# Kernel tuning notes

Measured on AMD Instinct MI355X. Metric: run time of the kernel, lower is better.

## Reference

```python
import jax, jax.numpy as jnp
from jax import lax

D_MODEL = 1024
BATCH = 16
SEQ = 2048
DEPTH = 1

GRID_W = 64
CTX_LEN = 256
EPS = 1e-6
N_MOD = 9
D_FF = 2816
HEAD_DIM = 64
N_Q_HEADS = 8
N_KV_HEADS = 2
GROUP = N_Q_HEADS // N_KV_HEADS
ATT_WIDTH = N_Q_HEADS * HEAD_DIM
KV_WIDTH = N_KV_HEADS * HEAD_DIM
Q_BLOCK = 128
ROPE_THETA = 10000.0
ROPE_PAIRS = HEAD_DIM // 4
ATT_SCALE = HEAD_DIM ** -0.5
HG_HEADS = 4
HG_DK = 128
HG_DV = 128
HG_WIDTH = HG_HEADS * HG_DK
HG_VWIDTH = HG_HEADS * HG_DV
HG_SCALE = HG_DK ** -0.5
CHUNK = 64
IN_SPLITS = (ATT_WIDTH, KV_WIDTH, KV_WIDTH, HG_WIDTH, HG_VWIDTH, HG_WIDTH, HG_WIDTH, HG_VWIDTH, D_MODEL, D_MODEL)
D_IN = sum(IN_SPLITS)


def rms_norm(x, gain):
    xf = x.astype(jnp.float32)
    y = xf * lax.rsqrt(jnp.mean(xf * xf, axis=-1, keepdims=True) + EPS)
    return (y * gain.astype(jnp.float32)).astype(x.dtype)


def modulation(cvec, w_mod_l, b_mod_l):
    m = jax.nn.silu(cvec) @ w_mod_l + b_mod_l
    return jnp.split(m[:, None, :], N_MOD, axis=-1)


def pre(h, g_pre, shift, scale):
    return rms_norm(h, g_pre) * (1.0 + scale) + shift


def post(y, g_post, gate):
    return gate * rms_norm(y, g_post)


def swiglu(u, w_gate, w_up, w_down):
    return (jax.nn.silu(u @ w_gate) * (u @ w_up)) @ w_down


def heads(a, d):
    return a.reshape(*a.shape[:-1], -1, d)


def split_in(p):
    out, start = [], 0
    for size in IN_SPLITS:
        out.append(p[..., start:start + size])
        start += size
    return out


def axial_rope(rows):
    row = jnp.repeat(jnp.arange(rows, dtype=jnp.float32), GRID_W)
    col = jnp.tile(jnp.arange(GRID_W, dtype=jnp.float32), rows)
    inv_freq = ROPE_THETA ** (-jnp.arange(ROPE_PAIRS, dtype=jnp.float32) / ROPE_PAIRS)
    ang_r = row[:, None] * inv_freq
    ang_c = col[:, None] * inv_freq
    ang = jnp.concatenate([ang_r, ang_r, ang_c, ang_c], axis=-1)
    return jnp.cos(ang), jnp.sin(ang)


def apply_rope(x, cos, sin):
    xa = x.reshape(*x.shape[:-1], 2, 2, ROPE_PAIRS)
    rot = jnp.stack([-xa[..., 1, :], xa[..., 0, :]], axis=-2).reshape(x.shape)
    return x * cos[:, None, :].astype(x.dtype) + rot * sin[:, None, :].astype(x.dtype)


def gqa_softmax(q, k, v):
    s = jnp.einsum('bqkgd,bskd->bkgqs', q, k).astype(jnp.float32) * ATT_SCALE
    p = jax.nn.softmax(s, axis=-1).astype(v.dtype)
    return jnp.einsum('bkgqs,bskd->bqkgd', p, v)


def latent_attention(q, k, v, k_ctx, v_ctx):
    bsz, t = q.shape[:2]
    k_all = jnp.concatenate([k, k_ctx], axis=1)
    v_all = jnp.concatenate([v, v_ctx], axis=1)
    nb = t // Q_BLOCK
    qb = jnp.moveaxis(q.reshape(bsz, nb, Q_BLOCK, N_KV_HEADS, GROUP, HEAD_DIM), 1, 0)
    o = lax.map(lambda qi: gqa_softmax(qi, k_all, v_all), qb)
    return jnp.moveaxis(o, 0, 1).reshape(bsz, t, ATT_WIDTH)


def att_kv(p, k_gain, cos=None, sin=None):
    k = rms_norm(heads(p[1], HEAD_DIM), k_gain)
    if cos is not None:
        k = apply_rope(k, cos, sin)
    return k, heads(p[2], HEAD_DIM)


def att_q(p, q_gain, cos=None, sin=None):
    q = rms_norm(heads(p[0], HEAD_DIM), q_gain)
    if cos is not None:
        q = apply_rope(q, cos, sin)
    return q.reshape(*q.shape[:2], N_KV_HEADS, GROUP, HEAD_DIM)


def forget_gate(f_raw, lb):
    lbh = lb.reshape(HG_HEADS, HG_DK)
    f = lbh + (1.0 - lbh) * jax.nn.sigmoid(heads(f_raw, HG_DK).astype(jnp.float32))
    return 1.0 - f, jnp.log(f)


def chunk_states(k, v, g, s0):
    bsz, t, h, dk = k.shape
    n = t // CHUNK
    kc = k.reshape(bsz, n, CHUNK, h, dk)
    vc = v.reshape(bsz, n, CHUNK, h, -1)
    b = jnp.cumsum(g.reshape(bsz, n, CHUNK, h, dk), axis=2)
    b_last = b[:, :, -1]
    ds = jnp.einsum('bnshk,bnshv->bnhkv', kc * jnp.exp(b_last[:, :, None] - b), vc)

    def step(s, inp):
        ds_n, dec_n = inp
        return dec_n[..., None] * s + ds_n, s

    s_fin, s_prev = lax.scan(step, s0, (jnp.moveaxis(ds, 1, 0), jnp.moveaxis(jnp.exp(b_last), 1, 0)))
    return jnp.moveaxis(s_prev, 0, 1), s_fin, b


def chunk_output(q, k, v, b, s_prev):
    bsz, t, h, dk = q.shape
    n = t // CHUNK
    qc = q.reshape(bsz, n, CHUNK, h, dk)
    kc = k.reshape(bsz, n, CHUNK, h, dk)
    vc = v.reshape(bsz, n, CHUNK, h, -1)
    b_mid = b[:, :, CHUNK // 2 - 1:CHUNK // 2]
    s = jnp.einsum('bnchk,bnshk->bnhcs', qc * jnp.exp(b - b_mid), kc * jnp.exp(b_mid - b))
    s = jnp.where(jnp.tril(jnp.ones((CHUNK, CHUNK), dtype=bool)), s, 0.0)
    o = (jnp.einsum('bnhcs,bnshv->bnchv', s, vc)
         + jnp.einsum('bnchk,bnhkv->bnchv', qc * jnp.exp(b), s_prev))
    return o.reshape(bsz, t, h, -1)


def hgrn_direction(q_x, v_x, f_x, q_c, v_c, f_c, lb):
    k_x, g_x = forget_gate(f_x, lb)
    k_c, g_c = forget_gate(f_c, lb)
    s0 = jnp.zeros((v_c.shape[0], HG_HEADS, HG_DK, HG_DV), jnp.float32)
    sp_c, sf_c, b_c = chunk_states(k_c, v_c, g_c, s0)
    sp_x, _, b_x = chunk_states(k_x, v_x, g_x, sf_c)
    o_x = chunk_output(q_x, k_x, v_x, b_x, sp_x)
    o_c = chunk_output(q_c, k_c, v_c, b_c, sp_c) if q_c is not None else None
    return o_x, o_c


def hg_query(p):
    return jax.nn.silu(heads(p[3], HG_DK).astype(jnp.float32)) * HG_SCALE


def hg_out(o, g_raw, hg_gain, dtype):
    o = rms_norm(o, hg_gain) * jax.nn.silu(heads(g_raw, HG_DV).astype(jnp.float32))
    return o.reshape(*o.shape[:2], HG_VWIDTH).astype(dtype)


def rev(a):
    return jnp.flip(a, axis=1)


def hgrn_branch(px, pc, lb_l, hg_gain, with_ctx):
    q_x = hg_query(px)
    v_x = heads(px[4], HG_DV).astype(jnp.float32)
    v_c = heads(pc[4], HG_DV).astype(jnp.float32)
    q_c = hg_query(pc) if with_ctx else None
    of_x, of_c = hgrn_direction(q_x, v_x, px[5], q_c, v_c, pc[5], lb_l[0])
    ob_x, ob_c = hgrn_direction(rev(q_x), rev(v_x), rev(px[6]),
                                rev(q_c) if with_ctx else None, rev(v_c), rev(pc[6]), lb_l[1])
    o_x = hg_out(of_x + rev(ob_x), px[7], hg_gain, px[7].dtype)
    o_c = hg_out(of_c + rev(ob_c), pc[7], hg_gain, pc[7].dtype) if with_ctx else None
    return o_x, o_c


def merge(p, o_att, o_hg, w_att_out_l, w_hg_out_l, w_o_l):
    y = jax.nn.sigmoid(p[8]) * (o_att @ w_att_out_l) + jax.nn.sigmoid(p[9]) * (o_hg @ w_hg_out_l)
    return y @ w_o_l


def token_mixer(ux, uc, cos, sin, w_in_l, q_gain, k_gain, lb_l, hg_gain,
                w_att_out_l, w_hg_out_l, w_o_l, with_ctx):
    px = split_in(ux @ w_in_l)
    pc = split_in(uc @ w_in_l)
    k_x, v_x = att_kv(px, k_gain, cos, sin)
    k_c, v_c = att_kv(pc, k_gain)
    o_att_x = latent_attention(att_q(px, q_gain, cos, sin), k_x, v_x, k_c, v_c)
    o_hg_x, o_hg_c = hgrn_branch(px, pc, lb_l, hg_gain, with_ctx)
    y_x = merge(px, o_att_x, o_hg_x, w_att_out_l, w_hg_out_l, w_o_l)
    y_c = None
    if with_ctx:
        q_c = att_q(pc, q_gain)
        o_att_c = gqa_softmax(q_c, k_c, v_c).reshape(*uc.shape[:2], ATT_WIDTH)
        y_c = merge(pc, o_att_c, o_hg_c, w_att_out_l, w_hg_out_l, w_o_l)
    return y_x, y_c


def setup_inputs(seed: int = 0) -> dict:
    key = jax.random.key(seed)
    ks = jax.random.split(key, 20)
    nrm = lambda k, shape, s: jax.random.normal(k, shape, jnp.float32) * s
    gain = lambda k, shape: 1.0 + 0.02 * jax.random.normal(k, shape, jnp.float32)
    return {
        "x": nrm(ks[0], (BATCH, SEQ, D_MODEL), 1.0),
        "c": nrm(ks[1], (BATCH, D_MODEL), 1.0),
        "ctx": nrm(ks[2], (BATCH, CTX_LEN, D_MODEL), 1.0),
        "c_ctx": nrm(ks[3], (D_MODEL,), 1.0),
        "w_mod": nrm(ks[4], (DEPTH, D_MODEL, N_MOD * D_MODEL), 0.5 * D_MODEL ** -0.5),
        "b_mod": nrm(ks[5], (DEPTH, N_MOD * D_MODEL), 0.02),
        "norm_pre": gain(ks[6], (DEPTH, 3, D_MODEL)),
        "norm_post": gain(ks[7], (DEPTH, 3, D_MODEL)),
        "ffn_w_gate": nrm(ks[8], (DEPTH, 2, D_MODEL, D_FF), D_MODEL ** -0.5),
        "ffn_w_up": nrm(ks[9], (DEPTH, 2, D_MODEL, D_FF), D_MODEL ** -0.5),
        "ffn_w_down": nrm(ks[10], (DEPTH, 2, D_FF, D_MODEL), D_FF ** -0.5),
        "w_in": nrm(ks[11], (DEPTH, D_MODEL, D_IN), D_MODEL ** -0.5),
        "q_norm": gain(ks[12], (DEPTH, HEAD_DIM)),
        "k_norm": gain(ks[13], (DEPTH, HEAD_DIM)),
        "hg_lower_bound": nrm(ks[14], (2, DEPTH + 1, HG_WIDTH), 0.1),
        "hg_norm": gain(ks[15], (DEPTH, HG_DV)),
        "w_att_out": nrm(ks[16], (DEPTH, ATT_WIDTH, D_MODEL), ATT_WIDTH ** -0.5),
        "w_hg_out": nrm(ks[17], (DEPTH, HG_VWIDTH, D_MODEL), HG_VWIDTH ** -0.5),
        "w_o": nrm(ks[18], (DEPTH, D_MODEL, D_MODEL), D_MODEL ** -0.5),
    }


def reference(x, c, ctx, c_ctx, w_mod, b_mod, norm_pre, norm_post, ffn_w_gate, ffn_w_up, ffn_w_down,
              w_in, q_norm, k_norm, hg_lower_bound, hg_norm, w_att_out, w_hg_out, w_o):
    t = x.shape[1]
    rows = t // GRID_W
    cos, sin = axial_rope(rows)
    lb_all = jnp.cumsum(jax.nn.softmax(hg_lower_bound.astype(jnp.float32), axis=1), axis=1)
    h_c = ctx
    for l in range(DEPTH):
        last = l == DEPTH - 1
        mx = modulation(c, w_mod[l], b_mod[l])
        mc = modulation(c_ctx[None, :], w_mod[l], b_mod[l])
        ffn1 = lambda h, m: 0.5 * post(swiglu(pre(h, norm_pre[l, 0], m[0], m[1]), ffn_w_gate[l, 0],
                                              ffn_w_up[l, 0], ffn_w_down[l, 0]), norm_post[l, 0], m[2])
        x = x + ffn1(x, mx)
        h_c = h_c + ffn1(h_c, mc)
        ux = pre(x, norm_pre[l, 1], mx[3], mx[4])
        uc = pre(h_c, norm_pre[l, 1], mc[3], mc[4])
        y_x, y_c = token_mixer(ux, uc, cos, sin, w_in[l], q_norm[l], k_norm[l], lb_all[:, l], hg_norm[l],
                               w_att_out[l], w_hg_out[l], w_o[l], with_ctx=not last)
        x = x + post(y_x, norm_post[l, 1], mx[5])
        ffn2 = lambda h, m: 0.5 * post(swiglu(pre(h, norm_pre[l, 2], m[6], m[7]), ffn_w_gate[l, 1],
                                              ffn_w_up[l, 1], ffn_w_down[l, 1]), norm_post[l, 2], m[8])
        if not last:
            h_c = h_c + post(y_c, norm_post[l, 1], mc[5])
            h_c = h_c + ffn2(h_c, mc)
        x = x + ffn2(x, mx)
    return x
```

## Files before the change

kernel.hip:

```cpp
#include <hip/hip_runtime.h>
#include <hip/hip_cooperative_groups.h>
#include <cstdio>
#include <cstdint>
namespace cg = cooperative_groups;
__device__ __forceinline__ int opaque_tid() { int t; asm volatile("v_mov_b32 %0, %1" : "=v"(t) : "v"((int)threadIdx.x)); return t; }
namespace pg8 {
#define PG8_LAS __attribute__((address_space(3)))
typedef unsigned short bf16_t;
typedef short bf16x8 __attribute__((ext_vector_type(8)));
typedef float f32x4 __attribute__((ext_vector_type(4)));
typedef unsigned u32x4 __attribute__((ext_vector_type(4)));
constexpr int BM = 256, BK = 64, HALF = 128, HTB = HALF * BK * 2  , STAGE_BYTES = 8 * HTB, NXCD = 8, WGM = 8;

__host__ __device__ __forceinline__ int lds_byte(int r, int c) { const int st = (r >> 4) * 2 + (c >> 5), rr = r & 15, cc = c & 31, ob = rr * 64 + cc * 2; return st * 1024 + (ob ^ (((ob >> 9) & 1) << 5)); }
__host__ __device__ __forceinline__ void stage_rc(int b, int& R, int& C) { const int st = b / 1024, sb = b % 1024, swz = sb ^ (((sb >> 9) & 1) << 5); R = (st >> 1) * 16 + swz / 64; C = (st & 1) * 32 + (swz % 64) / 2; }
__host__ __device__ __forceinline__ int perm32(int rho) { const int n = rho >> 4, i = rho & 15; return 8 * (i >> 2) + 4 * n + (i & 3); }

struct Unit { int pm, pn; };
struct Gemm { const bf16_t* A; const bf16_t* Bt; int M, N, K; };

struct StaticOrder {
    int nM, nN, nwg, G, c;
    __host__ __device__ void init(int M, int N, int G_, int c_) { nM = M / BM; nN = N / BM; nwg = nM * nN; G = G_; c = c_; }
    __host__ __device__ bool next(int i, Unit& u) const {
// ... 426 lines not shown
                    const size_t r = (size_t)(row0 + ai * 128 + m * 16); const int c = col0 + bj * 128;
                    const u32x4 ga = *(const u32x4*)(P + r * PW + 2560 + c), gb = *(const u32x4*)(P + r * PW + 3584 + c);
                    const float q0 = bflo(ga.x) * __builtin_amdgcn_rcpf(bflo(gb.x)), q1 = bfhi(ga.x) * __builtin_amdgcn_rcpf(bfhi(gb.x));
                    const float q2 = bflo(ga.y) * __builtin_amdgcn_rcpf(bflo(gb.y)), q3 = bfhi(ga.y) * __builtin_amdgcn_rcpf(bfhi(gb.y));
                    const float q4 = bflo(ga.z) * __builtin_amdgcn_rcpf(bflo(gb.z)), q5 = bfhi(ga.z) * __builtin_amdgcn_rcpf(bfhi(gb.z));
                    const float q6 = bflo(ga.w) * __builtin_amdgcn_rcpf(bflo(gb.w)), q7 = bfhi(ga.w) * __builtin_amdgcn_rcpf(bfhi(gb.w));
                    acc[ai][bj][m][0] *= (f32x4){q0, q1, q2, q3}; acc[ai][bj][m][1] *= (f32x4){q4, q5, q6, q7};
                    asm volatile("" ::: "memory");
                }
    }
    __device__ __forceinline__ void operator()(const f32x4 (&acc)[2][2][4][2], const Unit& u, int wr, int wc, int fr, int fq) const {
        const int row0 = u.pm * 256 + wr * 64 + fr, col0 = u.pn * 256 + wc * 32 + 8 * fq;
#pragma unroll
        for (int ai = 0; ai < 2; ++ai)
#pragma unroll
            for (int m = 0; m < 4; ++m)
#pragma unroll
                for (int bj = 0; bj < 2; ++bj) {
                    const size_t r = (size_t)(row0 + ai * 128 + m * 16); const int c = col0 + bj * 128;
                    const u32x4 g = *(const u32x4*)(P + r * PW + 3584 + c);
                    const f32x4 a = acc[ai][bj][m][0], b = acc[ai][bj][m][1];
                    u32x4 w; w.x = pk2(a[0] * bflo(g.x), a[1] * bfhi(g.x)); w.y = pk2(a[2] * bflo(g.y), a[3] * bfhi(g.y)); w.z = pk2(b[0] * bflo(g.z), b[1] * bfhi(g.z)); w.w = pk2(b[2] * bflo(g.w), b[3] * bfhi(g.w));
                    *(u32x4*)(Yo + r * D + c) = w;
                }
    }
};
struct EpiIn {
    static constexpr bool PERM = true, AFTER_DRAIN = false, HAS_MID = false;
    bf16_t* P; bf16_t* Pc; bf16_t* Qn; bf16_t* Kn; bf16_t* Vt; const float* qg; const float* kg; const float* lb; const float* rope;
    __device__ __forceinline__ void operator()(const f32x4 (&acc)[2][2][4][2], const Unit& u, int wr, int wc, int fr, int fq) const {
        const int pn = u.pn; const bool isctx = u.pm >= 128;
        const int row0 = u.pm * 256 + wr * 64 + fr;
        if (pn <= 2) {
            if (pn == 2 && wc >= 2) {
                const int kvh = wc - 2;
#pragma unroll
                for (int ai = 0; ai < 2; ++ai)
#pragma unroll
                    for (int m = 0; m < 4; ++m) {
                        const int row = row0 + ai * 128 + m * 16;
                        int b, key; if (!isctx) { b = row >> 11; key = row & 2047; } else { const int rc = row - TL; b = rc >> 8; key = SEQ + (rc & 255); }
                        bf16_t* base = Vt + (size_t)((b * 2 + kvh) * 64) * NKEY + key;
#pragma unroll
                        for (int bj = 0; bj < 2; ++bj)
#pragma unroll
                            for (int n = 0; n < 2; ++n)
#pragma unroll
                                for (int j = 0; j < 4; j += 2) {
                                    const unsigned w = pk2(acc[ai][bj][m][n][j], acc[ai][bj][m][n][j + 1]);
                                    const int d = 32 * bj + 8 * fq + 4 * n + j;
                                    base[(size_t)d * NKEY] = (bf16_t)(w & 0xffffu); base[(size_t)(d + 1) * NKEY] = (bf16_t)(w >> 16);
                                }
                    }
            } else {
                const bool isk = (pn == 2);
                const float* gain = isk ? kg : qg;
                float gn[2][8];
#pragma unroll
                for (int bj = 0; bj < 2; ++bj)
#pragma unroll
                    for (int e = 0; e < 8; ++e) gn[bj][e] = gain[32 * bj + 8 * fq + e];
                const float osc = isk ? 1.0f : (0.125f * 1.4426950408889634f);
#pragma unroll
                for (int ai = 0; ai < 2; ++ai)
#pragma unroll
                    for (int m = 0; m < 4; ++m) {
                        const int row = row0 + ai * 128 + m * 16;
                        float y[2][8]; float ss = 0.f;
#pragma unroll
                        for (int bj = 0; bj < 2; ++bj)
#pragma unroll
                            for (int n = 0; n < 2; ++n)
#pragma unroll
                                for (int j = 0; j < 4; ++j) { const float v = acc[ai][bj][m][n][j]; y[bj][n * 4 + j] = v; ss += v * v; }
                        ss += __shfl_xor(ss, 16); ss += __shfl_xor(ss, 32);
                        const float rstd = rsqrtf(ss * (1.0f / 64.0f) + EPS);
#pragma unroll
                        for (int bj = 0; bj < 2; ++bj)
#pragma unroll
                            for (int e = 0; e < 8; ++e) y[bj][e] *= rstd * gn[bj][e];
                        if (!isctx) {
                            const int t = row & 2047;
#pragma unroll
                            for (int bj = 0; bj < 2; ++bj) {
                                const int pos = bj ? (t & 63) : (t >> 6);
                                const float* rp = rope + (pos * 16 + 8 * (fq & 1)) * 2;
#pragma unroll
                                for (int e = 0; e < 8; e += 2) {
                                    const f32x4 cs = *(const f32x4*)(rp + e * 2);
                                    const float p0 = __shfl_xor(y[bj][e], 32), p1 = __shfl_xor(y[bj][e + 1], 32);
                                    const float s0 = (fq >> 1) ? p0 : -p0, s1 = (fq >> 1) ? p1 : -p1;
                                    y[bj][e] = y[bj][e] * cs[0] + s0 * cs[1]; y[bj][e + 1] = y[bj][e + 1] * cs[2] + s1 * cs[3];
                                }
                            }
                        }
                        bf16_t* dst;
                        if (!isk) dst = Qn + (size_t)row * 512 + (4 * pn + wc) * 64 + 8 * fq;
                        else { int b, key; if (!isctx) { b = row >> 11; key = row & 2047; } else { const int rc = row - TL; b = rc >> 8; key = SEQ + (rc & 255); }
                               dst = Kn + ((size_t)(b * 2 + wc) * NKEY + key) * 64 + 8 * fq; }
#pragma unroll
                        for (int bj = 0; bj < 2; ++bj) {
                            u32x4 w; w.x = pk2(y[bj][0] * osc, y[bj][1] * osc); w.y = pk2(y[bj][2] * osc, y[bj][3] * osc); w.z = pk2(y[bj][4] * osc, y[bj][5] * osc); w.w = pk2(y[bj][6] * osc, y[bj][7] * osc);
                            *(u32x4*)(dst + 32 * bj) = w;
                        }
                    }
            }
        } else {
            const int cls = (pn <= 4) ? 0 : (pn <= 6) ? 1 : (pn <= 8) ? 2 : (pn <= 10) ? 3 : (pn <= 12) ? 4 : 5;
#pragma unroll
            for (int bj = 0; bj < 2; ++bj) {
                const int c = pn * 256 + bj * 128 + wc * 32 + 8 * fq;
                float lbv[8];
                if (cls == 2 || cls == 3) {
                    const float* lp = lb + (cls == 3 ? 512 : 0) + (c - (cls == 3 ? 2304 : 1792));
#pragma unroll
                    for (int e = 0; e < 8; ++e) lbv[e] = 1.0f - lp[e];
                }
#pragma unroll
                for (int ai = 0; ai < 2; ++ai)
#pragma unroll
                    for (int m = 0; m < 4; ++m) {
                        const int row = row0 + ai * 128 + m * 16;
                        float v[8];
#pragma unroll
                        for (int n = 0; n < 2; ++n)
#pragma unroll
                            for (int j = 0; j < 4; ++j) v[n * 4 + j] = acc[ai][bj][m][n][j];
                        u32x4 w;
                        if (cls == 0) {
#pragma unroll
                            for (int e = 0; e < 8; ++e) v[e] = siluf_(v[e]) * 0.08838834764831845f; }
                        else if (cls == 4) {
#pragma unroll
                            for (int e = 0; e < 8; ++e) v[e] = siluf_(v[e]); }
                        else if (cls == 5) {
#pragma unroll
                            for (int e = 0; e < 8; ++e) v[e] = sigmoidf_(v[e]); }
                        if (cls == 2 || cls == 3) {
#pragma unroll
                            for (int e = 0; e < 8; ++e) v[e] = lbv[e] * sigmoidf_(-v[e]);
                            w.x = pkh2(v[0], v[1]); w.y = pkh2(v[2], v[3]); w.z = pkh2(v[4], v[5]); w.w = pkh2(v[6], v[7]);
                        } else { w.x = pk2(v[0], v[1]); w.y = pk2(v[2], v[3]); w.z = pk2(v[4], v[5]); w.w = pk2(v[6], v[7]); }
                        if (!isctx) *(u32x4*)(P + (size_t)row * PW + (c - 768)) = w;
                        else *(u32x4*)(Pc + (size_t)(row - TL) * PCW + (c - 1280)) = w;
                    }
            }
        }
    }
};

constexpr int AK_PITCH = 144, AV_PITCH = 136, AK_BYTES = 64 * AK_PITCH, AV_BYTES = 64 * AV_PITCH;
constexpr int ATILE_BYTES = AK_BYTES + AV_BYTES;
#define ATT_TILE(TT_, SC_, SN_) do { \
        const int tl = (TT_ + 2 < NT) ? TT_ + 2 : NT - 1; \
        const u32x4 kreg = *(const u32x4*)(Kb + (size_t)(tl * 64 + srow) * 64 + sch * 8); \
        const u32x4 vreg = *(const u32x4*)(Vb + (size_t)srow * NKEY + tl * 64 + sch * 8); \
_Pragma("unroll") \
        for (int kb = 0; kb < 2; ++kb) { \
_Pragma("unroll") \
            for (int i = 0; i < 16; ++i) SN_[kb][i] = 0.f; \
_Pragma("unroll") \
            for (int ks = 0; ks < 4; ++ks) { const bf16x8 a = *(const LAS bf16x8*)(lds + bufn + kroff + 32 * kb * AK_PITCH + 32 * ks); \
                SN_[kb] = __builtin_amdgcn_mfma_f32_32x32x16_bf16(a, qf[ks], SN_[kb], 0, 0, 0); } \
        } \
        f32x2_t m2 = {0.f, 0.f}; \
        if (!BOUNDED) { \
            float mx = SC_[0][0]; \
_Pragma("unroll") \
            for (int i = 1; i < 16; ++i) mx = fmaxf(mx, SC_[0][i]); \
_Pragma("unroll") \
            for (int i = 0; i < 16; ++i) mx = fmaxf(mx, SC_[1][i]); \
            mx = fmaxf(mx, __shfl_xor(mx, 32)); \
            const float mnew = fmaxf(mrun, mx); \
            if (__any(mnew > mrun)) { \
                const float alpha = __builtin_amdgcn_exp2f(mrun - mnew); \
                lrun *= alpha; \
_Pragma("unroll") \
                for (int i = 0; i < 16; ++i) { o[0][i] *= alpha; o[1][i] *= alpha; } \
            } \
            mrun = mnew; \
            m2 = (f32x2_t){mnew, mnew}; \
        } \
        float psx = 0.f, psy = 0.f; \
        u32x4 pw[2][2]; \
_Pragma("unroll") \
        for (int kb = 0; kb < 2; ++kb) \
_Pragma("unroll") \
            for (int ks = 0; ks < 2; ++ks) { \
                unsigned w4[4]; \
_Pragma("unroll") \
                for (int j2 = 0; j2 < 4; ++j2) { \
                    f32x2_t v = (f32x2_t){SC_[kb][8 * ks + 2 * j2], SC_[kb][8 * ks + 2 * j2 + 1]}; \
                    if (!BOUNDED) v -= m2; \
                    v.x = __builtin_amdgcn_exp2f(v.x); v.y = __builtin_amdgcn_exp2f(v.y); \
                    psx += v.x; psy += v.y; w4[j2] = pk2(v.x, v.y); \
                } \
                pw[kb][ks] = (u32x4){w4[0], w4[1], w4[2], w4[3]}; \
            } \
        lrun += psx + psy; \
_Pragma("unroll") \
        for (int kb = 0; kb < 2; ++kb) \
_Pragma("unroll") \
            for (int ks = 0; ks < 2; ++ks) { \
                const bf16x8 pf = __builtin_bit_cast(bf16x8, pw[kb][ks]); \
_Pragma("unroll") \
                for (int db = 0; db < 2; ++db) { \
                    LAS unsigned char* vp = lds + bufc + vroff + 32 * db * AV_PITCH + (32 * kb + 16 * ks) * 2; \
                    const u32x2 lo = *(const LAS u32x2*)vp, hi = *(const LAS u32x2*)(vp + 16); \
                    const bf16x8 a = __builtin_bit_cast(bf16x8, (u32x4){lo.x, lo.y, hi.x, hi.y}); \
                    o[db] = __builtin_amdgcn_mfma_f32_32x32x16_bf16(a, pf, o[db], 0, 0, 0); \
                } \
            } \
        *(LAS u32x4*)(lds + bufw + kwoff) = kreg; \
        { LAS u32x2* vp = (LAS u32x2*)(lds + bufw + vwoff); vp[0] = (u32x2){vreg.x, vreg.y}; vp[1] = (u32x2){vreg.z, vreg.w}; } \
        __syncthreads(); \
        { const int tmp = bufc; bufc = bufn; bufn = bufw; bufw = tmp; } \
    } while (0)
template <bool BOUNDED>
__device__ __forceinline__ void attn_unit(int unit, float cb, const bf16_t* __restrict__ Kn, const bf16_t* __restrict__ Vt, const bf16_t* __restrict__ QO, bf16_t* __restrict__ OM, LAS unsigned char* lds) {
    const int g = unit & 3, qb = (unit >> 2) & 7, bk = unit >> 5, b = bk >> 1, kvh = bk & 1, h = kvh * 4 + g;
    const int tid = opaque_tid(), wave = tid >> 6, lane = tid & 63, r32 = lane & 31, hh = lane >> 5;
    const size_t tok = (size_t)b * SEQ + qb * 256 + wave * 32 + r32;
    bf16x8 qf[4];
#pragma unroll
    for (int s = 0; s < 4; ++s) qf[s] = *(const bf16x8*)(QO + tok * 512 + h * 64 + 16 * s + 8 * hh);
    const bf16_t* Kb = Kn + (size_t)bk * NKEY * 64; const bf16_t* Vb = Vt + (size_t)bk * 64 * NKEY;
    const int srow = tid >> 3, sch = tid & 7;
    const int kwoff = srow * AK_PITCH + sch * 16, vwoff = AK_BYTES + srow * AV_PITCH + sch * 16;
    const int kroff = r32 * AK_PITCH + 16 * hh, vroff = AK_BYTES + r32 * AV_PITCH + 8 * hh;
    f32x16 o[2];
#pragma unroll
    for (int i = 0; i < 16; ++i) { o[0][i] = 0.f; o[1][i] = 0.f; }
    float mrun = -1e30f, lrun = 0.f;
    constexpr int NT = NKEY / 64;
#pragma unroll
    for (int sb = 0; sb < 2; ++sb) {
        const u32x4 kr = *(const u32x4*)(Kb + (size_t)(sb * 64 + srow) * 64 + sch * 8);
        const u32x4 vr = *(const u32x4*)(Vb + (size_t)srow * NKEY + sb * 64 + sch * 8);
        *(LAS u32x4*)(lds + sb * ATILE_BYTES + kwoff) = kr;
        LAS u32x2* vp = (LAS u32x2*)(lds + sb * ATILE_BYTES + vwoff); vp[0] = (u32x2){vr.x, vr.y}; vp[1] = (u32x2){vr.z, vr.w};
    }
    __syncthreads();
    f32x16 sc[2];
#pragma unroll
    for (int kb = 0; kb < 2; ++kb) {
#pragma unroll
        for (int i = 0; i < 16; ++i) sc[kb][i] = 0.f;
#pragma unroll
        for (int ks = 0; ks < 4; ++ks) { const bf16x8 a = *(const LAS bf16x8*)(lds + kroff + 32 * kb * AK_PITCH + 32 * ks);
            sc[kb] = __builtin_amdgcn_mfma_f32_32x32x16_bf16(a, qf[ks], sc[kb], 0, 0, 0); }
    }
    int bufc = 0, bufn = ATILE_BYTES, bufw = 2 * ATILE_BYTES;
    f32x16 sd[2];
    for (int t = 0; t < NT; t += 2) {
        ATT_TILE(t, sc, sd);
        ATT_TILE(t + 1, sd, sc);
    }
    const float l = lrun + __shfl_xor(lrun, 32); const float inv = 1.0f / l;
#pragma unroll
    for (int db = 0; db < 2; ++db)
#pragma unroll
        for (int g4 = 0; g4 < 4; ++g4) {
            u32x2 w; w.x = pk2(o[db][4 * g4] * inv, o[db][4 * g4 + 1] * inv); w.y = pk2(o[db][4 * g4 + 2] * inv, o[db][4 * g4 + 3] * inv);
            *(u32x2*)(OM + tok * 1024 + h * 64 + 32 * db + 8 * g4 + 4 * hh) = w;
        }
}

constexpr int HQ1 = 0, HK1 = 17408, HQH = 34816, HKT = 52224, HVT = 68608, HAI = 84992, HTOT = 94208, HEL = 102400;
constexpr int HP = 272;
__device__ __forceinline__ int swz128(int row, int s) { return row * 128 + (((((s >> 3) ^ (row >> 3) ^ (row >> 1)) & 7)) << 4) + (s & 7) * 2; }
__device__ __forceinline__ void hgrn_item(int item, const bf16_t* __restrict__ P, const bf16_t* __restrict__ Pc, bf16_t* __restrict__ OHF, bf16_t* __restrict__ OHB, LAS unsigned char* lds) {
    const int dir = item & 1, head = (item >> 1) & 3, b = item >> 3;
    const int tid = opaque_tid(), w = tid >> 6, lane = tid & 63, l15 = lane & 15, q4 = lane >> 4;
    const int cgi = tid & 31, sg = tid >> 5;
    const int sp = tid >> 4, vg = tid & 15;
    bf16_t* Oout = dir ? OHB : OHF;
    f32x4 S[8];
#pragma unroll
    for (int i = 0; i < 8; ++i) S[i] = (f32x4){0.f, 0.f, 0.f, 0.f};
#define HG_LOAD(NC) do { const int n_ = (NC); const bool ic_ = n_ < 4; const int nn_ = ic_ ? n_ : n_ - 4; \
        _Pragma("unroll") for (int st = 0; st < 4; ++st) { const int pos = 64 * nn_ + 4 * sg + st; \
            if (ic_) { const int tk = dir ? (CTXL - 1 - pos) : pos; const bf16_t* rp = Pc + (size_t)(b * CTXL + tk) * PCW; \
                kraw[st] = *(const u32x2*)(rp + 512 + dir * 512 + head * 128 + 4 * cgi); qraw[st] = (u32x2){0u, 0u}; } \
            else { const int tk = dir ? (SEQ - 1 - pos) : pos; const bf16_t* rp = P + (size_t)(b * SEQ + tk) * PW; \
                kraw[st] = *(const u32x2*)(rp + 1024 + dir * 512 + head * 128 + 4 * cgi); qraw[st] = *(const u32x2*)(rp + head * 128 + 4 * cgi); } } \
        _Pragma("unroll") for (int e = 0; e < 2; ++e) { const int pos = 64 * nn_ + 2 * sp + e; \
            if (ic_) { const int tk = dir ? (CTXL - 1 - pos) : pos; vraw[e] = *(const u32x4*)(Pc + (size_t)(b * CTXL + tk) * PCW + head * 128 + 8 * vg); } \
            else { const int tk = dir ? (SEQ - 1 - pos) : pos; vraw[e] = *(const u32x4*)(P + (size_t)(b * SEQ + tk) * PW + 512 + head * 128 + 8 * vg); } } } while (0)
    u32x2 kraw[4], qraw[4]; u32x4 vraw[2];
    HG_LOAD(0);
    for (int n = 0; n < 36; ++n) {
        const bool isctx = n < 4; const int nn = isctx ? n : n - 4;
        f32x4 kv[4], El[4];
#pragma unroll
        for (int st = 0; st < 4; ++st) {
            kv[st] = (f32x4){hlo(kraw[st].x), hhi(kraw[st].x), hlo(kraw[st].y), hhi(kraw[st].y)};
            const f32x4 f = 1.0f - kv[st];
            El[st] = (st == 0) ? f : El[st - 1] * f;
        }
        *(LAS f32x4*)(lds + HTOT + (sg * 128 + 4 * cgi) * 4) = El[3];
        __syncthreads();
        f32x4 pre = (f32x4){1.f, 1.f, 1.f, 1.f}, mypre = pre, emid = pre;
#pragma unroll
        for (int s2 = 0; s2 < 16; ++s2) {
            const f32x4 tv = *(const LAS f32x4*)(lds + HTOT + (s2 * 128 + 4 * cgi) * 4);
            if (s2 == sg) mypre = pre;
            pre *= tv;
            if (s2 == 7) emid = pre;
        }
        const f32x4 elast = pre;
        f32x4 remid; remid[0] = __frcp_rn(emid[0]); remid[1] = __frcp_rn(emid[1]); remid[2] = __frcp_rn(emid[2]); remid[3] = __frcp_rn(emid[3]);
        f32x4 kh[4], Rv[4];
        { const f32x4 E3 = mypre * El[3];
          Rv[3][0] = __builtin_amdgcn_rcpf(E3[0]); Rv[3][1] = __builtin_amdgcn_rcpf(E3[1]); Rv[3][2] = __builtin_amdgcn_rcpf(E3[2]); Rv[3][3] = __builtin_amdgcn_rcpf(E3[3]);
          Rv[2] = Rv[3] * (1.0f - kv[3]); Rv[1] = Rv[2] * (1.0f - kv[2]); Rv[0] = Rv[1] * (1.0f - kv[1]); }
#pragma unroll
        for (int st = 0; st < 4; ++st) {
            const f32x4 E = mypre * El[st];
            const f32x4 R = Rv[st];
            const f32x4 kr = kv[st] * R;
            kh[st] = kr * elast;
            if (!isctx) {
                const f32x4 qv = (f32x4){bflo(qraw[st].x), bfhi(qraw[st].x), bflo(qraw[st].y), bfhi(qraw[st].y)};
                const f32x4 qe = qv * E, q1 = qe * remid, k1 = kr * emid;
                const int off = (4 * sg + st) * HP + 8 * cgi;
                *(LAS u32x2*)(lds + HQH + off) = (u32x2){pk2(qe[0], qe[1]), pk2(qe[2], qe[3])};
                *(LAS u32x2*)(lds + HQ1 + off) = (u32x2){pk2(q1[0], q1[1]), pk2(q1[2], q1[3])};
                *(LAS u32x2*)(lds + HK1 + off) = (u32x2){pk2(k1[0], k1[1]), pk2(k1[2], k1[3])};
            }
        }
#pragma unroll
        for (int i = 0; i < 4; ++i) {
            const int ch = 4 * cgi + i;
            *(LAS u32x2*)(lds + HKT + swz128(ch, 4 * sg)) = (u32x2){pk2(kh[0][i], kh[1][i]), pk2(kh[2][i], kh[3][i])};
        }
        if (sg == 0) *(LAS f32x4*)(lds + HEL + 16 * cgi) = elast;
        {
            const unsigned a[4] = {vraw[0].x, vraw[0].y, vraw[0].z, vraw[0].w}, c2[4] = {vraw[1].x, vraw[1].y, vraw[1].z, vraw[1].w};
#pragma unroll
            for (int i = 0; i < 4; ++i) {
                const unsigned lo = (a[i] & 0xffffu) | (c2[i] << 16), hi = (a[i] >> 16) | (c2[i] & 0xffff0000u);
                *(LAS unsigned*)(lds + HVT + swz128(8 * vg + 2 * i, 2 * sp)) = lo;
                *(LAS unsigned*)(lds + HVT + swz128(8 * vg + 2 * i + 1, 2 * sp)) = hi;
            }
        }
        if (n + 1 < 36) HG_LOAD(n + 1);
        __syncthreads();
        f32x4 O[4];
#pragma unroll
        for (int i = 0; i < 4; ++i) O[i] = (f32x4){0.f, 0.f, 0.f, 0.f};
        if (!isctx) {
#pragma unroll
            for (int tt = 0; tt < 2; ++tt) {
                const int tl = 2 * w + tt, st_ = tl >> 2, ct = tl & 3;
                f32x4 c4 = (f32x4){0.f, 0.f, 0.f, 0.f};
                if (st_ <= ct) {
#pragma unroll
                    for (int ks = 0; ks < 4; ++ks) {
                        const bf16x8 a = *(const LAS bf16x8*)(lds + HK1 + (16 * st_ + l15) * HP + (32 * ks + 8 * q4) * 2);
                        const bf16x8 bb = *(const LAS bf16x8*)(lds + HQ1 + (16 * ct + l15) * HP + (32 * ks + 8 * q4) * 2);
                        c4 = __builtin_amdgcn_mfma_f32_16x16x32_bf16(a, bb, c4, 0, 0, 0);
                    }
                    const int cc = 16 * ct + l15, s0 = 16 * st_ + 4 * q4;
#pragma unroll
                    for (int j = 0; j < 4; ++j) if (s0 + j > cc) c4[j] = 0.f;
                }
                *(LAS u32x2*)(lds + HAI + (16 * ct + l15) * 144 + (16 * st_ + 4 * q4) * 2) = (u32x2){pk2(c4[0], c4[1]), pk2(c4[2], c4[3])};
            }
#pragma unroll
            for (int ks = 0; ks < 4; ++ks) {
                const f32x4 s0 = S[2 * ks], s1 = S[2 * ks + 1];
                const bf16x8 a = __builtin_bit_cast(bf16x8, (u32x4){pk2(s0[0], s0[1]), pk2(s0[2], s0[3]), pk2(s1[0], s1[1]), pk2(s1[2], s1[3])});
#pragma unroll
                for (int ct = 0; ct < 4; ++ct) {
                    LAS unsigned char* qp = lds + HQH + (16 * ct + l15) * HP + (32 * ks + 4 * q4) * 2;
                    const u32x2 lo = *(const LAS u32x2*)qp, hi = *(const LAS u32x2*)(qp + 32);
                    const bf16x8 bb = __builtin_bit_cast(bf16x8, (u32x4){lo.x, lo.y, hi.x, hi.y});
                    O[ct] = __builtin_amdgcn_mfma_f32_16x16x32_bf16(a, bb, O[ct], 0, 0, 0);
                }
            }
            __syncthreads();
#pragma unroll
            for (int ks = 0; ks < 2; ++ks) {
                const bf16x8 a = *(const LAS bf16x8*)(lds + HVT + swz128(16 * w + l15, 32 * ks + 8 * q4));
#pragma unroll
                for (int ct = 0; ct < 4; ++ct) {
                    const bf16x8 bb = *(const LAS bf16x8*)(lds + HAI + (16 * ct + l15) * 144 + (32 * ks + 8 * q4) * 2);
                    O[ct] = __builtin_amdgcn_mfma_f32_16x16x32_bf16(a, bb, O[ct], 0, 0, 0);
                }
            }
#pragma unroll
            for (int ct = 0; ct < 4; ++ct) {
                const int pos = 64 * nn + 16 * ct + l15; const int tk = dir ? (SEQ - 1 - pos) : pos;
                *(u32x2*)(Oout + (size_t)(b * SEQ + tk) * 512 + head * 128 + 16 * w + 4 * q4) = (u32x2){pk2(O[ct][0], O[ct][1]), pk2(O[ct][2], O[ct][3])};
            }
        }
        {
            bf16x8 vb2[2];
#pragma unroll
            for (int ks = 0; ks < 2; ++ks) vb2[ks] = *(const LAS bf16x8*)(lds + HVT + swz128(16 * w + l15, 32 * ks + 8 * q4));
#pragma unroll
            for (int cht = 0; cht < 8; ++cht) {
                const f32x4 el = *(const LAS f32x4*)(lds + HEL + (16 * cht + 4 * q4) * 4);
                S[cht] *= el;
#pragma unroll
                for (int ks = 0; ks < 2; ++ks) {
                    const bf16x8 a = *(const LAS bf16x8*)(lds + HKT + swz128(16 * cht + l15, 32 * ks + 8 * q4));
                    S[cht] = __builtin_amdgcn_mfma_f32_16x16x32_bf16(a, vb2[ks], S[cht], 0, 0, 0);
                }
            }
        }
    }
    __syncthreads();
}

__device__ __forceinline__ void hg_out_pass(const bf16_t* __restrict__ OHF, const bf16_t* __restrict__ OHB, const bf16_t* __restrict__ P, const float* __restrict__ hgain, bf16_t* __restrict__ OM) {
    const int tid_ = opaque_tid(); const int lane = tid_ & 63, wave = tid_ >> 6;
    float gn[8];
#pragma unroll
    for (int e = 0; e < 8; ++e) gn[e] = hgain[(lane & 15) * 8 + e];
    const int W = (int)gridDim.x * 8, gw = (int)blockIdx.x * 8 + wave;
    const int rpw = (TL + W - 1) / W;
    const int r0 = gw * rpw, r1 = (r0 + rpw < TL) ? r0 + rpw : TL;
    if (r0 < r1) {
        u32x4 a = *(const u32x4*)(OHF + (size_t)r0 * 512 + lane * 8), c = *(const u32x4*)(OHB + (size_t)r0 * 512 + lane * 8), gt = *(const u32x4*)(P + (size_t)r0 * PW + 2048 + lane * 8);
        for (int r = r0; r < r1; ++r) {
            u32x4 an = a, cn = c, gtn = gt;
            if (r + 1 < r1) { an = *(const u32x4*)(OHF + (size_t)(r + 1) * 512 + lane * 8); cn = *(const u32x4*)(OHB + (size_t)(r + 1) * 512 + lane * 8); gtn = *(const u32x4*)(P + (size_t)(r + 1) * PW + 2048 + lane * 8); }
            float v[8] = {bflo(a.x) + bflo(c.x), bfhi(a.x) + bfhi(c.x), bflo(a.y) + bflo(c.y), bfhi(a.y) + bfhi(c.y), bflo(a.z) + bflo(c.z), bfhi(a.z) + bfhi(c.z), bflo(a.w) + bflo(c.w), bfhi(a.w) + bfhi(c.w)};
            float ss = 0.f;
#pragma unroll
            for (int e = 0; e < 8; ++e) ss += v[e] * v[e];
            ss += __shfl_xor(ss, 1); ss += __shfl_xor(ss, 2); ss += __shfl_xor(ss, 4); ss += __shfl_xor(ss, 8);
            const float rstd = rsqrtf(ss * (1.0f / 128.0f) + EPS);
            const float gg[8] = {bflo(gt.x), bfhi(gt.x), bflo(gt.y), bfhi(gt.y), bflo(gt.z), bfhi(gt.z), bflo(gt.w), bfhi(gt.w)};
#pragma unroll
            for (int e = 0; e < 8; ++e) v[e] = v[e] * rstd * gn[e] * gg[e];
            u32x4 wv; wv.x = pk2(v[0], v[1]); wv.y = pk2(v[2], v[3]); wv.z = pk2(v[4], v[5]); wv.w = pk2(v[6], v[7]);
            *(u32x4*)(OM + (size_t)r * 1024 + 512 + lane * 8) = wv;
            a = an; c = cn; gt = gtn;
        }
    }
}

#define XB_TMO      128
#define XB_XCNT(j)  (256  + 64 * (j))
#define XB_XCNT(j)  (256  + 64 * (j))
#define XB_XSUB(j)  (1280 + 64 * (j))
#define XB_XGEN(j)  (2304 + 64 * (j))
#define XB_TOP      3328
#define XB_TOPGEN   3392
#define XCD_BAR_WORDS 3456
#define XB_SPIN_CAP (1u << 18)

__device__ __forceinline__ unsigned xb_ld(unsigned* p)              { return __hip_atomic_load(p, __ATOMIC_RELAXED, __HIP_MEMORY_SCOPE_AGENT); }
__device__ __forceinline__ unsigned xb_add(unsigned* p, unsigned v) { return __hip_atomic_fetch_add(p, v, __ATOMIC_RELAXED, __HIP_MEMORY_SCOPE_AGENT); }
__device__ __forceinline__ unsigned xb_xcc_id() { return (unsigned)__builtin_amdgcn_s_getreg((3 << 11) | 20) & 0xFu; }
#define XB_SPIN(cond, bar) do { unsigned _sp = 0; while (cond) { __builtin_amdgcn_s_sleep(1); \
    if ((++_sp & 255u) == 0u) { if (xb_ld(&(bar)[XB_TMO])) break; if (_sp > XB_SPIN_CAP) { atomicAdd(&(bar)[XB_TMO], 1u); break; } } } } while (0)

struct XcdBarrier {
    unsigned* bar; unsigned x;
    volatile LAS unsigned* st;
};

__device__ __forceinline__ XcdBarrier xcd_barrier_post(unsigned* bar, volatile LAS unsigned* st) {
    XcdBarrier b; b.bar = bar; b.x = xb_xcc_id(); b.st = st;
    if (threadIdx.x == 0) (void)xb_add(&bar[XB_XCNT(b.x)], 1u);
    return b;
}
__device__ __forceinline__ void xcd_barrier_complete(unsigned* bar, unsigned x, unsigned& nloc, unsigned& nx) {
    const unsigned G = gridDim.x * gridDim.y * gridDim.z;
    unsigned sum, cnt, mine, sp = 0u;
    for (;;) {
        sum = 0u; cnt = 0u; mine = 0u;
#pragma unroll
        for (unsigned j = 0; j < 16; ++j) { const unsigned c = xb_ld(&bar[XB_XCNT(j)]); sum += c; cnt += (c > 0u) ? 1u : 0u; mine = (j == x) ? c : mine; }
        if (sum == G) break;
        __builtin_amdgcn_s_sleep(1);
        if ((++sp & 255u) == 0u) { if (xb_ld(&bar[XB_TMO])) break; if (sp > XB_SPIN_CAP) { atomicAdd(&bar[XB_TMO], 1u); break; } }
    }
    nloc = mine > 0u ? mine : 1u; nx = cnt > 0u ? cnt : 1u;
}

__device__ __forceinline__ void xcd_barrier(const XcdBarrier& b) {
    asm volatile("s_waitcnt vmcnt(0)" ::: "memory");
    __syncthreads();
    if (threadIdx.x == 0) {
        unsigned* bar = b.bar;
        __builtin_amdgcn_s_waitcnt(0);
        unsigned nloc = b.st[0], nx = b.st[1];
        if (nloc == 0u) { xcd_barrier_complete(bar, b.x, nloc, nx); b.st[0] = nloc; b.st[1] = nx; }
        const unsigned old = xb_add(&bar[XB_XSUB(b.x)], 1u);
        const unsigned gen = old / nloc;
        if (old + 1u == (gen + 1u) * nloc) {
            __builtin_amdgcn_fence(__ATOMIC_RELEASE, "agent");
            asm volatile("s_waitcnt vmcnt(0)" ::: "memory");
            const unsigned og = xb_add(&bar[XB_TOP], 1u);
            const unsigned tg = og / nx;
            if (og + 1u == (tg + 1u) * nx) xb_add(&bar[XB_TOPGEN], 1u);
            else XB_SPIN(xb_ld(&bar[XB_TOPGEN]) == tg, bar);
            __builtin_amdgcn_fence(__ATOMIC_ACQUIRE, "agent");
            xb_add(&bar[XB_XGEN(b.x)], 1u);
            asm volatile("s_waitcnt vmcnt(0)" ::: "memory");
        } else {
            XB_SPIN(xb_ld(&bar[XB_XGEN(b.x)]) == gen, bar);
            __builtin_amdgcn_fence(__ATOMIC_ACQUIRE, "agent");
            asm volatile("s_waitcnt vmcnt(0)" ::: "memory");
        }
    }
    __syncthreads();
}


#define grid_sync_all(gb) xcd_barrier(gb)

__global__ void __launch_bounds__(NTHREADS, 2) fwd_megakernel(Params p) {
    extern __shared__ __attribute__((aligned(16))) unsigned char lds_raw[];
    LAS unsigned char* lds = (LAS unsigned char*)lds_raw;
    cg::grid_group grid = cg::this_grid();
    { volatile LAS unsigned* st0 = (volatile LAS unsigned*)(lds + MISC_OFF + 32); if (threadIdx.x < 2) st0[threadIdx.x] = 0u; }
    __syncthreads();
    XcdBarrier gb = xcd_barrier_post((unsigned*)(p.ws + WS_CTL + 1024), (volatile LAS unsigned*)(lds + MISC_OFF + 32));
    const int G = (int)gridDim.x, bx = (int)blockIdx.x;
    unsigned char* ws = p.ws;
    const float* x = p.in[0]; const float* ctx = p.in[2];
    const float* npre = p.in[6]; const float* npost = p.in[7];
    float* mod = (float*)(ws + WS_MOD);
    bf16_t* U = (bf16_t*)(ws + WS_U); bf16_t* H = (bf16_t*)(ws + WS_BIG); bf16_t* Y = (bf16_t*)(ws + WS_Y); bf16_t* P = (bf16_t*)(ws + WS_BIG);
    bf16_t* Pc = (bf16_t*)(ws + WS_FW); bf16_t* QO = (bf16_t*)(ws + WS_Q); bf16_t* Kn = (bf16_t*)(ws + WS_K); bf16_t* Vt = (bf16_t*)(ws + WS_VT);
    bf16_t* OHF = (bf16_t*)(ws + WS_OHF); bf16_t* OHB = (bf16_t*)(ws + WS_OHB);
    bf16_t* X1B = (bf16_t*)p.out;
    bf16_t* X2B = OHF;
    bf16_t* OM = U;
    bf16_t* YB = OHF;
    float* out = p.out;

    p0_prep(p, lds);
    asm volatile("s_waitcnt vmcnt(0) lgkmcnt(0)" ::: "memory");
    grid.sync();
    if (threadIdx.x < 64) { __builtin_amdgcn_fence(__ATOMIC_ACQUIRE, "agent"); asm volatile("s_waitcnt vmcnt(0)" ::: "memory"); }
    __syncthreads();
    norm_pass(nullptr, x, ctx, nullptr, mod, nullptr, 0, 0.f, nullptr, nullptr, npre + 0 * D, 0, 1, U, TT);
    grid_sync_all(gb);
    { pg8::Gemm g{U, (const bf16_t*)(ws + WS_FW), TT, 2 * DFF, D}; pg8::StaticOrder S; S.init(TT, 2 * DFF, G, bx);
      EpiSwiGLU E{H}; pg8::gemm_phase<EpiSwiGLU, pg8::StaticOrder, true, true>(lds, g, S, E); }
    grid_sync_all(gb);
    { pg8::Gemm g{H, (const bf16_t*)(ws + WS_FW + 11534336), TT, D, DFF}; pg8::StaticOrder S; S.init(TT, D, G, bx);
      EpiStore E{Y, D}; pg8::gemm_phase<EpiStore, pg8::StaticOrder, true, true>(lds, g, S, E); }
    grid_sync_all(gb);
    norm_pass(Y, x, ctx, nullptr, mod, npost + 0 * D, 2, 0.5f, nullptr, X1B, npre + 1 * D, 3, 4, U, TT);
    grid_sync_all(gb);
    { pg8::Gemm g{U, (const bf16_t*)(ws + WS_WIN), TT, DIN, D}; InOrder S; S.init(G, bx);
      EpiIn E{P, Pc, QO, Kn, Vt, p.in[12], p.in[13], (const float*)(ws + WS_LB), (const float*)(ws + WS_ROPE)};
      pg8::gemm_phase<EpiIn, InOrder, true, true>(lds, g, S, E); }
    grid_sync_all(gb);
    {
        for (int it = bx; it < 128; it += G) hgrn_item(it, P, Pc, OHF, OHB, lds);
        unsigned* ctl = (unsigned*)(ws + WS_CTL);
        const float att_cb = ((const float*)(ws + WS_ROPE))[2048]; const bool att_bounded = att_cb <= 30.0f;
        volatile LAS unsigned* bc = (volatile LAS unsigned*)(lds + MISC_OFF);
        for (;;) {
            __syncthreads();
            if (threadIdx.x == 0) bc[0] = atomicAdd(ctl, 1u);
            __syncthreads();
            const unsigned unit = bc[0];
            if (unit >= 1024u) break;
            if (att_bounded) attn_unit<true>((int)unit, att_cb, Kn, Vt, QO, OM, lds); else attn_unit<false>((int)unit, 0.f, Kn, Vt, QO, OM, lds);
        }
    }
    grid_sync_all(gb);
    hg_out_pass(OHF, OHB, P, p.in[15], OM);
    grid_sync_all(gb);
    { pg8::Gemm g{OM, (const bf16_t*)(ws + WS_WAO), TL, D, D}; pg8::StaticOrder S; S.init(TL, D, G, bx);
      EpiMerge2 E{YB, P}; pg8::gemm_phase<EpiMerge2, pg8::StaticOrder, true, true>(lds, g, S, E); }
    grid_sync_all(gb);
    { pg8::Gemm g{YB, (const bf16_t*)(ws + WS_WO), TL, D, D}; pg8::StaticOrder S; S.init(TL, D, G, bx);
      EpiStore E{Y, D}; pg8::gemm_phase<EpiStore, pg8::StaticOrder, true, true>(lds, g, S, E); }
    transpose_jobs(p, 1, 3, (LAS float*)lds);
    grid_sync_all(gb);
    norm_pass(Y, nullptr, nullptr, X1B, mod, npost + 1 * D, 5, 1.0f, nullptr, X2B, npre + 2 * D, 6, 7, U, TL);
    grid_sync_all(gb);
    { pg8::Gemm g{U, (const bf16_t*)(ws + WS_Q), TL, 2 * DFF, D}; pg8::StaticOrder S; S.init(TL, 2 * DFF, G, bx);
      EpiSwiGLU E{H}; pg8::gemm_phase<EpiSwiGLU, pg8::StaticOrder, true, true>(lds, g, S, E); }
    grid_sync_all(gb);
    { pg8::Gemm g{H, (const bf16_t*)(ws + WS_Q + 11534336), TL, D, DFF}; pg8::StaticOrder S; S.init(TL, D, G, bx);
      EpiStore E{Y, D}; pg8::gemm_phase<EpiStore, pg8::StaticOrder, true, true>(lds, g, S, E); }
    grid_sync_all(gb);
    norm_pass(Y, nullptr, nullptr, X2B, mod, npost + 2 * D, 8, 0.5f, out, nullptr, nullptr, 0, 0, nullptr, TL);
}

extern "C" void kernel_launch(void* const* d_in, const int* in_sizes, int n_in, void* d_out, int out_size, void* d_ws, size_t ws_size, hipStream_t stream) {
    static int grid_blocks = 0;
    if (grid_blocks == 0) {
        int dev = 0, cus = 0, per_cu = 0;
        hipGetDevice(&dev);
        hipDeviceGetAttribute(&cus, hipDeviceAttributeMultiprocessorCount, dev);
        hipFuncSetAttribute((const void*)fwd_megakernel, hipFuncAttributeMaxDynamicSharedMemorySize, LDS_BYTES);
        hipOccupancyMaxActiveBlocksPerMultiprocessor(&per_cu, (const void*)fwd_megakernel, NTHREADS, LDS_BYTES);
        if (per_cu < 1) per_cu = 1;
        if (per_cu > 1) per_cu = 1;
        grid_blocks = cus * per_cu;
        if (ws_size < WS_END) fprintf(stderr, "kernel_launch: workspace too small: %zu < %zu\n", ws_size, (size_t)WS_END);
        (void)hipGetLastError();
    }
    (void)hipMemsetAsync((unsigned char*)d_ws + WS_CTL, 0, 16384, stream);
    Params p{};
    for (int i = 0; i < 19; ++i) p.in[i] = (const float*)d_in[i];
    p.out = (float*)d_out; p.ws = (unsigned char*)d_ws;
    void* args[] = {&p};
    hipError_t e = hipLaunchCooperativeKernel((const void*)fwd_megakernel, dim3(grid_blocks), dim3(NTHREADS), args, LDS_BYTES, stream);
    if (e != hipSuccess) fprintf(stderr, "cooperative launch failed: %s (grid %d)\n", hipGetErrorString(e), grid_blocks);
}
```

Before: 2.301 ms.

## Prefetch next attention unit's Q and K/V tiles during current unit's tail

```diff
diff --git a/kernel.hip b/kernel.hip
--- a/kernel.hip
+++ b/kernel.hip
@@ -602,9 +602,10 @@
 constexpr int AK_PITCH = 144, AV_PITCH = 136, AK_BYTES = 64 * AK_PITCH, AV_BYTES = 64 * AV_PITCH;
 constexpr int ATILE_BYTES = AK_BYTES + AV_BYTES;
 #define ATT_TILE(TT_, SC_, SN_) do { \
-        const int tl = (TT_ + 2 < NT) ? TT_ + 2 : NT - 1; \
-        const u32x4 kreg = *(const u32x4*)(Kb + (size_t)(tl * 64 + srow) * 64 + sch * 8); \
-        const u32x4 vreg = *(const u32x4*)(Vb + (size_t)srow * NKEY + tl * 64 + sch * 8); \
+        const bool own_ = ((TT_) + 2 < NT); const int tl = own_ ? (TT_) + 2 : (TT_) + 2 - NT; \
+        const bf16_t* Ks_ = own_ ? Kb : Kbn; const bf16_t* Vs_ = own_ ? Vb : Vbn; \
+        const u32x4 kreg = *(const u32x4*)(Ks_ + (size_t)(tl * 64 + srow) * 64 + sch * 8); \
+        const u32x4 vreg = *(const u32x4*)(Vs_ + (size_t)srow * NKEY + tl * 64 + sch * 8); \
 _Pragma("unroll") \
         for (int kb = 0; kb < 2; ++kb) { \
 _Pragma("unroll") \
@@ -667,53 +668,87 @@
         { const int tmp = bufc; bufc = bufn; bufn = bufw; bufw = tmp; } \
     } while (0)
 template <bool BOUNDED>
-__device__ __forceinline__ void attn_unit(int unit, float cb, const bf16_t* __restrict__ Kn, const bf16_t* __restrict__ Vt, const bf16_t* __restrict__ QO, bf16_t* __restrict__ OM, LAS unsigned char* lds) {
-    const int g = unit & 3, qb = (unit >> 2) & 7, bk = unit >> 5, b = bk >> 1, kvh = bk & 1, h = kvh * 4 + g;
+__device__ __forceinline__ void attn_phase(unsigned* ctl, const bf16_t* __restrict__ Kn, const bf16_t* __restrict__ Vt, const bf16_t* __restrict__ QO, bf16_t* __restrict__ OM, LAS unsigned char* lds) {
+    volatile LAS unsigned* bc = (volatile LAS unsigned*)(lds + MISC_OFF);
     const int tid = opaque_tid(), wave = tid >> 6, lane = tid & 63, r32 = lane & 31, hh = lane >> 5;
-    const size_t tok = (size_t)b * SEQ + qb * 256 + wave * 32 + r32;
-    bf16x8 qf[4];
-#pragma unroll
-    for (int s = 0; s < 4; ++s) qf[s] = *(const bf16x8*)(QO + tok * 512 + h * 64 + 16 * s + 8 * hh);
-    const bf16_t* Kb = Kn + (size_t)bk * NKEY * 64; const bf16_t* Vb = Vt + (size_t)bk * 64 * NKEY;
     const int srow = tid >> 3, sch = tid & 7;
     const int kwoff = srow * AK_PITCH + sch * 16, vwoff = AK_BYTES + srow * AV_PITCH + sch * 16;
     const int kroff = r32 * AK_PITCH + 16 * hh, vroff = AK_BYTES + r32 * AV_PITCH + 8 * hh;
-    f32x16 o[2];
-#pragma unroll
-    for (int i = 0; i < 16; ++i) { o[0][i] = 0.f; o[1][i] = 0.f; }
-    float mrun = -1e30f, lrun = 0.f;
     constexpr int NT = NKEY / 64;
-#pragma unroll
-    for (int sb = 0; sb < 2; ++sb) {
-        const u32x4 kr = *(const u32x4*)(Kb + (size_t)(sb * 64 + srow) * 64 + sch * 8);
-        const u32x4 vr = *(const u32x4*)(Vb + (size_t)srow * NKEY + sb * 64 + sch * 8);
-        *(LAS u32x4*)(lds + sb * ATILE_BYTES + kwoff) = kr;
-        LAS u32x2* vp = (LAS u32x2*)(lds + sb * ATILE_BYTES + vwoff); vp[0] = (u32x2){vr.x, vr.y}; vp[1] = (u32x2){vr.z, vr.w};
-    }
-    __syncthreads();
-    f32x16 sc[2];
-#pragma unroll
-    for (int kb = 0; kb < 2; ++kb) {
-#pragma unroll
-        for (int i = 0; i < 16; ++i) sc[kb][i] = 0.f;
-#pragma unroll
-        for (int ks = 0; ks < 4; ++ks) { const bf16x8 a = *(const LAS bf16x8*)(lds + kroff + 32 * kb * AK_PITCH + 32 * ks);
-            sc[kb] = __builtin_amdgcn_mfma_f32_32x32x16_bf16(a, qf[ks], sc[kb], 0, 0, 0); }
-    }
+    __syncthreads();
+    if (tid == 0) bc[0] = atomicAdd(ctl, 1u);
+    __syncthreads();
+    unsigned cur = bc[0];
+    if (cur >= 1024u) return;
+    bf16x8 qf[4];
+    {
+        const int g = cur & 3, qb = (cur >> 2) & 7, bk = cur >> 5, b = bk >> 1, kvh = bk & 1, h = kvh * 4 + g;
+        const size_t tok = (size_t)b * SEQ + qb * 256 + wave * 32 + r32;
+#pragma unroll
+        for (int s = 0; s < 4; ++s) qf[s] = *(const bf16x8*)(QO + tok * 512 + h * 64 + 16 * s + 8 * hh);
+        const bf16_t* Kb = Kn + (size_t)bk * NKEY * 64; const bf16_t* Vb = Vt + (size_t)bk * 64 * NKEY;
+#pragma unroll
+        for (int sb = 0; sb < 2; ++sb) {
+            const u32x4 kr = *(const u32x4*)(Kb + (size_t)(sb * 64 + srow) * 64 + sch * 8);
+            const u32x4 vr = *(const u32x4*)(Vb + (size_t)srow * NKEY + sb * 64 + sch * 8);
+            *(LAS u32x4*)(lds + sb * ATILE_BYTES + kwoff) = kr;
+            LAS u32x2* vp = (LAS u32x2*)(lds + sb * ATILE_BYTES + vwoff); vp[0] = (u32x2){vr.x, vr.y}; vp[1] = (u32x2){vr.z, vr.w};
+        }
+    }
+    __syncthreads();
     int bufc = 0, bufn = ATILE_BYTES, bufw = 2 * ATILE_BYTES;
-    f32x16 sd[2];
-    for (int t = 0; t < NT; t += 2) {
-        ATT_TILE(t, sc, sd);
-        ATT_TILE(t + 1, sd, sc);
-    }
-    const float l = lrun + __shfl_xor(lrun, 32); const float inv = 1.0f / l;
-#pragma unroll
-    for (int db = 0; db < 2; ++db)
-#pragma unroll
-        for (int g4 = 0; g4 < 4; ++g4) {
-            u32x2 w; w.x = pk2(o[db][4 * g4] * inv, o[db][4 * g4 + 1] * inv); w.y = pk2(o[db][4 * g4 + 2] * inv, o[db][4 * g4 + 3] * inv);
-            *(u32x2*)(OM + tok * 1024 + h * 64 + 32 * db + 8 * g4 + 4 * hh) = w;
-        }
+    int par = 1;
+    for (;;) {
+        const int g = cur & 3, qb = (cur >> 2) & 7, bk = cur >> 5, b = bk >> 1, kvh = bk & 1, h = kvh * 4 + g;
+        const size_t tok = (size_t)b * SEQ + qb * 256 + wave * 32 + r32;
+        const bf16_t* Kb = Kn + (size_t)bk * NKEY * 64; const bf16_t* Vb = Vt + (size_t)bk * 64 * NKEY;
+        const bf16_t* Kbn = Kb; const bf16_t* Vbn = Vb;
+        unsigned nxt = 0xffffffffu;
+        bf16x8 qn[4];
+#pragma unroll
+        for (int s = 0; s < 4; ++s) qn[s] = qf[s];
+        f32x16 o[2];
+#pragma unroll
+        for (int i = 0; i < 16; ++i) { o[0][i] = 0.f; o[1][i] = 0.f; }
+        float mrun = -1e30f, lrun = 0.f;
+        f32x16 sc[2];
+#pragma unroll
+        for (int kb = 0; kb < 2; ++kb) {
+#pragma unroll
+            for (int i = 0; i < 16; ++i) sc[kb][i] = 0.f;
+#pragma unroll
+            for (int ks = 0; ks < 4; ++ks) { const bf16x8 a = *(const LAS bf16x8*)(lds + bufc + kroff + 32 * kb * AK_PITCH + 32 * ks);
+                sc[kb] = __builtin_amdgcn_mfma_f32_32x32x16_bf16(a, qf[ks], sc[kb], 0, 0, 0); }
+        }
+        f32x16 sd[2];
+        for (int t = 0; t < NT; t += 2) {
+            if (t == NT - 8) { if (tid == 0) bc[par] = atomicAdd(ctl, 1u); }
+            if (t == NT - 4) {
+                nxt = bc[par];
+                if (nxt < 1024u) {
+                    const int gn = nxt & 3, qbn = (nxt >> 2) & 7, bkn = nxt >> 5, bn = bkn >> 1, hn = (bkn & 1) * 4 + gn;
+                    Kbn = Kn + (size_t)bkn * NKEY * 64; Vbn = Vt + (size_t)bkn * 64 * NKEY;
+                    const size_t tokn = (size_t)bn * SEQ + qbn * 256 + wave * 32 + r32;
+#pragma unroll
+                    for (int s = 0; s < 4; ++s) qn[s] = *(const bf16x8*)(QO + tokn * 512 + hn * 64 + 16 * s + 8 * hh);
+                }
+            }
+            ATT_TILE(t, sc, sd);
+            ATT_TILE(t + 1, sd, sc);
+        }
+        const float l = lrun + __shfl_xor(lrun, 32); const float inv = 1.0f / l;
+#pragma unroll
+        for (int db = 0; db < 2; ++db)
+#pragma unroll
+            for (int g4 = 0; g4 < 4; ++g4) {
+                u32x2 w; w.x = pk2(o[db][4 * g4] * inv, o[db][4 * g4 + 1] * inv); w.y = pk2(o[db][4 * g4 + 2] * inv, o[db][4 * g4 + 3] * inv);
+                *(u32x2*)(OM + tok * 1024 + h * 64 + 32 * db + 8 * g4 + 4 * hh) = w;
+            }
+        if (nxt >= 1024u) break;
+        cur = nxt; par ^= 1;
+#pragma unroll
+        for (int s = 0; s < 4; ++s) qf[s] = qn[s];
+    }
 }
 
 constexpr int HQ1 = 0, HK1 = 17408, HQH = 34816, HKT = 52224, HVT = 68608, HAI = 84992, HTOT = 94208, HEL = 102400;
@@ -1009,15 +1044,7 @@
         for (int it = bx; it < 128; it += G) hgrn_item(it, P, Pc, OHF, OHB, lds);
         unsigned* ctl = (unsigned*)(ws + WS_CTL);
         const float att_cb = ((const float*)(ws + WS_ROPE))[2048]; const bool att_bounded = att_cb <= 30.0f;
-        volatile LAS unsigned* bc = (volatile LAS unsigned*)(lds + MISC_OFF);
-        for (;;) {
-            __syncthreads();
-            if (threadIdx.x == 0) bc[0] = atomicAdd(ctl, 1u);
-            __syncthreads();
-            const unsigned unit = bc[0];
-            if (unit >= 1024u) break;
-            if (att_bounded) attn_unit<true>((int)unit, att_cb, Kn, Vt, QO, OM, lds); else attn_unit<false>((int)unit, 0.f, Kn, Vt, QO, OM, lds);
-        }
+        if (att_bounded) attn_phase<true>(ctl, Kn, Vt, QO, OM, lds); else attn_phase<false>(ctl, Kn, Vt, QO, OM, lds);
     }
     grid_sync_all(gb);
     hg_out_pass(OHF, OHB, P, p.in[15], OM);
```

Result: faster. 2.246 ms (-2.4%).
